# Optimization experiments

Hardware: AMD Instinct MI355X
Metric: run time of the kernel (lower is better)

The kernel has to match this reference:

```python
import math
import jax, jax.numpy as jnp
from jax import lax
import numpy as np

D_MODEL = 2048
BATCH = 8
SEQ = 2048
DEPTH = 4
DEC_BATCH = 32
DEC_SEQ = 64
PAST_LEN = 1024

CHUNK = 64
D_MIX = D_MODEL
A_HEADS = 4
A_HEAD_DIM = 128
A_WIDTH = A_HEADS * A_HEAD_DIM
IDX_HEADS = 16
IDX_DIM = 64
DSA_TOPK = 256
B_HEADS = 4
B_HEAD_DIM = 128
B_WIDTH = B_HEADS * B_HEAD_DIM
B_PREV_CHUNKS = 8
B_WIN = B_PREV_CHUNKS * CHUNK
REL_CLIP = 128
C_WIDTH = D_MIX - A_WIDTH - B_WIDTH
C_HEAD_DIM = 64
C_HEADS = C_WIDTH // C_HEAD_DIM
C_GROUPS = 4
C_STATE = 128
CONV_W = 4
CONV_DIM = C_WIDTH + 2 * C_GROUPS * C_STATE
D_FF = 4 * D_MODEL
ROPE_THETA = 500000.0
EPS = 1e-5

_COLS = (A_WIDTH, A_WIDTH, A_WIDTH, IDX_HEADS * IDX_DIM, IDX_DIM, IDX_HEADS,
         B_WIDTH, B_WIDTH, B_WIDTH,
         C_WIDTH, CONV_DIM, C_HEADS)
SPLIT_OFFSETS = tuple(int(v) for v in np.cumsum(_COLS)[:-1])
IN_COLS = int(sum(_COLS))


def rms_norm(x, w):
    x32 = x.astype(jnp.float32)
    y = x32 * lax.rsqrt(jnp.mean(x32 * x32, axis=-1, keepdims=True) + EPS)
    return y.astype(x.dtype) * w


def partial_rope(x, pos):
    d = x.shape[-1]
    rot = d // 4
    half = rot // 2
    inv = ROPE_THETA ** (-jnp.arange(half, dtype=jnp.float32) * 2.0 / rot)
    ang = pos.astype(jnp.float32)[:, None] * inv[None, :]
    cos = jnp.cos(ang)[None, :, None, :]
    sin = jnp.sin(ang)[None, :, None, :]
    x32 = x.astype(jnp.float32)
    x1, x2 = x32[..., :half], x32[..., half:rot]
    out = jnp.concatenate([x1 * cos - x2 * sin, x2 * cos + x1 * sin, x32[..., rot:]], axis=-1)
    return out.astype(x.dtype)


def dsa_select_attend(q, qi, wi, k, v, ki, limit, topk):
    S = k.shape[1]
    d = q.shape[-1]
    idx_logits = jnp.einsum('bqhd,bsd->bqhs', qi, ki).astype(jnp.float32) * IDX_DIM ** -0.5
    score = jnp.einsum('bqhs,bqh->bqs', jax.nn.relu(idx_logits), wi.astype(jnp.float32))
    admissible = jnp.arange(S) < limit
    score = jnp.where(admissible[None, None, :], score, -jnp.inf)
    _, sel = lax.top_k(score, topk)
    valid = sel < limit
    kg = jax.vmap(lambda kk, ii: kk[ii])(k, sel)
    vg = jax.vmap(lambda vv, ii: vv[ii])(v, sel)
    logits = jnp.einsum('bqhd,bqkhd->bhqk', q, kg).astype(jnp.float32) * d ** -0.5
    logits = jnp.where(valid[:, None, :, :], logits, -jnp.inf)
    p = jax.nn.softmax(logits, axis=-1).astype(v.dtype)
    return jnp.einsum('bhqk,bqkhd->bqhd', p, vg)


def dsa_prompt(q, qi, wi, k, v, ki):
    b, t = q.shape[:2]
    nc = t // CHUNK
    topk = min(DSA_TOPK, t // 4)

    def one_chunk(c):
        s0 = c * CHUNK
        sl = lambda a: lax.dynamic_slice_in_dim(a, s0, CHUNK, axis=1)
        return dsa_select_attend(sl(q), sl(qi), sl(wi), k, v, ki, s0 + CHUNK, topk)

    o = lax.map(one_chunk, jnp.arange(nc))
    return jnp.moveaxis(o, 0, 1).reshape(b, t, A_HEADS, A_HEAD_DIM)


def dsa_sample(q, qi, wi, k, v, ki):
    L = k.shape[1]
    topk = min(DSA_TOPK, L // 4)

    def one_seq(a):
        return dsa_select_attend(*[z[None] for z in a], L, topk)[0]

    return lax.map(one_seq, (q, qi, wi, k, v, ki))


def rel_bias(table, rel):
    return table[:, jnp.clip(rel, -REL_CLIP, REL_CLIP) + REL_CLIP]


def band_attn_prompt(q, k, v, table):
    b, t, h, d = q.shape
    nc = t // CHUNK
    nb = B_PREV_CHUNKS + 1
    qc = q.reshape(b, nc, CHUNK, h, d)
    pad = ((0, 0), (B_WIN, 0), (0, 0), (0, 0))
    kc = jnp.pad(k, pad).reshape(b, nc + B_PREV_CHUNKS, CHUNK, h, d)
    vc = jnp.pad(v, pad).reshape(b, nc + B_PREV_CHUNKS, CHUNK, h, d)
    band_idx = jnp.arange(nc)[:, None] + jnp.arange(nb)[None, :]
    kb = kc[:, band_idx].reshape(b, nc, nb * CHUNK, h, d)
    vb = vc[:, band_idx].reshape(b, nc, nb * CHUNK, h, d)
    j = jnp.arange(nb * CHUNK)
    rel = (B_WIN + jnp.arange(CHUNK))[:, None] - j[None, :]
    valid = (jnp.arange(nc)[:, None] * CHUNK - B_WIN + j[None, :]) >= 0
    logits = jnp.einsum('bcqhd,bckhd->bchqk', qc, kb).astype(jnp.float32) * d ** -0.5
    logits = logits + rel_bias(table, rel).astype(jnp.float32)[None, None]
    logits = jnp.where(valid[None, :, None, None, :], logits, -jnp.inf)
    p = jax.nn.softmax(logits, axis=-1).astype(v.dtype)
    o = jnp.einsum('bchqk,bckhd->bcqhd', p, vb)
    return o.reshape(b, t, h, d)


def band_attn_sample(q, k_new, v_new, k_buf, v_buf, table):
    t = q.shape[1]
    d = q.shape[-1]
    nbuf = k_buf.shape[1]
    k = jnp.concatenate([k_buf, k_new], axis=1)
    v = jnp.concatenate([v_buf, v_new], axis=1)
    rel = (nbuf + jnp.arange(t))[:, None] - jnp.arange(nbuf + t)[None, :]
    logits = jnp.einsum('bqhd,bkhd->bhqk', q, k).astype(jnp.float32) * d ** -0.5
    logits = logits + rel_bias(table, rel).astype(jnp.float32)[None]
    p = jax.nn.softmax(logits, axis=-1).astype(v.dtype)
    return jnp.einsum('bhqk,bkhd->bqhd', p, v)


def causal_dwconv(x, buf, w, bias):
    t = x.shape[1]
    xp = jnp.concatenate([buf, x], axis=1)
    y = bias + xp[:, 0:t] * w[0]
    for j in range(1, CONV_W):
        y = y + xp[:, j:j + t] * w[j]
    return y, xp[:, -(CONV_W - 1):]


def segsum(a):
    T = a.shape[-1]
    cs = jnp.cumsum(a, axis=-1)
    seg = cs[..., :, None] - cs[..., None, :]
    mask = jnp.tril(jnp.ones((T, T), dtype=bool))
    return jnp.where(mask, seg, -jnp.inf)


def ssd_scan(x, dt, a, bm, cm, h0, block):
    b, L, H, P = x.shape
    nc = L // block
    xd = (x * dt[..., None]).reshape(b, nc, block, H, P)
    ad = (dt * a).reshape(b, nc, block, H).transpose(0, 3, 1, 2)
    bm = bm.reshape(b, nc, block, H, -1)
    cm = cm.reshape(b, nc, block, H, -1)
    a_cs = jnp.cumsum(ad, axis=-1)
    decay_in = jnp.exp(segsum(ad))
    cb = jnp.einsum('bclhn,bcshn->bhcls', cm, bm)
    y_diag = jnp.einsum('bhcls,bcshp->bclhp', cb * decay_in, xd)
    decay_to_end = jnp.exp(a_cs[..., -1:] - a_cs)
    chunk_states = jnp.einsum('bclhn,bhcl,bclhp->bchpn', bm, decay_to_end, xd)
    states = jnp.concatenate([h0[:, None], chunk_states], axis=1)
    chunk_decay = jnp.exp(segsum(jnp.pad(a_cs[..., -1], ((0, 0), (0, 0), (1, 0)))))
    states = jnp.einsum('bhzc,bchpn->bzhpn', chunk_decay, states)
    h_in, h_last = states[:, :-1], states[:, -1]
    y_off = jnp.einsum('bclhn,bchpn,bhcl->bclhp', cm, h_in, jnp.exp(a_cs))
    return (y_diag + y_off).reshape(b, L, H, P), h_last


def ssd_mixer(z, xbc, dt_raw, conv_buf, h0, conv_w, conv_b, dt_bias, a_log, d_skip, gate_norm, block):
    f32 = jnp.float32
    b, t = z.shape[:2]
    xbc_c, new_buf = causal_dwconv(xbc, conv_buf, conv_w, conv_b)
    xbc_c = jax.nn.silu(xbc_c)
    xs, bs, cs = jnp.split(xbc_c, [C_WIDTH, C_WIDTH + C_GROUPS * C_STATE], axis=-1)
    rep = C_HEADS // C_GROUPS
    xs = xs.reshape(b, t, C_HEADS, C_HEAD_DIM).astype(f32)
    bs = jnp.repeat(bs.reshape(b, t, C_GROUPS, C_STATE).astype(f32), rep, axis=2)
    cs = jnp.repeat(cs.reshape(b, t, C_GROUPS, C_STATE).astype(f32), rep, axis=2)
    dt = jax.nn.softplus(dt_raw.astype(f32) + dt_bias.astype(f32))
    a = -jnp.exp(a_log.astype(f32))
    y, h_last = ssd_scan(xs, dt, a, bs, cs, h0.astype(f32), block)
    y = (y + d_skip.astype(f32)[:, None] * xs).reshape(b, t, C_WIDTH)
    g = (y * jax.nn.silu(z.astype(f32))).reshape(b, t, C_GROUPS, C_WIDTH // C_GROUPS)
    g = g * lax.rsqrt(jnp.mean(g * g, axis=-1, keepdims=True) + EPS)
    out = g.reshape(b, t, C_WIDTH).astype(z.dtype) * gate_norm
    return out, h_last.astype(z.dtype), new_buf


def trunk_layer(x, pos, lw, past):
    (norm1, w_in, w_out, b_rel, conv_w, conv_b, dt_bias, a_log, d_skip, gate_norm,
     norm2, w_up, w_down) = lw
    b, t, _ = x.shape
    h = rms_norm(x, norm1)
    proj = jnp.einsum('btd,de->bte', h, w_in)
    aq, ak, av, iq, ik, iw, bq, bk, bv, cz, cxbc, cdt = jnp.split(proj, SPLIT_OFFSETS, axis=-1)
    aq = partial_rope(aq.reshape(b, t, A_HEADS, A_HEAD_DIM), pos)
    ak = partial_rope(ak.reshape(b, t, A_HEADS, A_HEAD_DIM), pos)
    av = av.reshape(b, t, A_HEADS, A_HEAD_DIM)
    iq = partial_rope(iq.reshape(b, t, IDX_HEADS, IDX_DIM), pos)
    ik = partial_rope(ik.reshape(b, t, 1, IDX_DIM), pos)[:, :, 0]
    iw = iw * IDX_HEADS ** -0.5
    bq = bq.reshape(b, t, B_HEADS, B_HEAD_DIM)
    bk = bk.reshape(b, t, B_HEADS, B_HEAD_DIM)
    bv = bv.reshape(b, t, B_HEADS, B_HEAD_DIM)
    if past is None:
        o_a = dsa_prompt(aq, iq, iw, ak, av, ik)
        o_b = band_attn_prompt(bq, bk, bv, b_rel)
        conv_buf = jnp.zeros((b, CONV_W - 1, CONV_DIM), x.dtype)
        h0 = jnp.zeros((b, C_HEADS, C_HEAD_DIM, C_STATE), jnp.float32)
        block = CHUNK
        nkeep = min(B_WIN, t)
        b_k_rows, b_v_rows = bk[:, t - nkeep:], bv[:, t - nkeep:]
    else:
        pk, pv, pki, pbk, pbv, ph, pconv = past
        o_a = dsa_sample(aq, iq, iw,
                         jnp.concatenate([pk, ak], axis=1),
                         jnp.concatenate([pv, av], axis=1),
                         jnp.concatenate([pki, ik], axis=1))
        o_b = band_attn_sample(bq, bk, bv, pbk, pbv, b_rel)
        conv_buf, h0, block = pconv, ph, t
        b_k_rows, b_v_rows = bk, bv
    o_c, h_last, conv_new = ssd_mixer(cz, cxbc, cdt, conv_buf, h0, conv_w, conv_b,
                                      dt_bias, a_log, d_skip, gate_norm, block)
    mix = jnp.concatenate([o_a.reshape(b, t, A_WIDTH), o_b.reshape(b, t, B_WIDTH), o_c], axis=-1)
    x = x + jnp.einsum('bte,ed->btd', mix, w_out)
    u = jax.nn.relu(jnp.einsum('btd,df->btf', rms_norm(x, norm2), w_up))
    x = x + jnp.einsum('btf,fd->btd', jnp.square(u), w_down)
    return x, (ak, av, ik, b_k_rows, b_v_rows, h_last, conv_new)


def stack_states(states):
    return [jnp.stack([s[i] for s in states], axis=0) for i in range(7)]


def setup_inputs(seed: int = 0) -> dict:
    key = jax.random.key(seed)
    ks = jax.random.split(key, 24)
    f32 = jnp.float32
# ... rest of the reference not shown
```

## Files before the change

### kernel.hip

```cpp
#include <hip/hip_runtime.h>
#include <cstdio>
#include <cstdint>
#include <cstddef>
namespace pg8 {
#define PG8_LAS __attribute__((address_space(3)))
typedef unsigned short bf16_t;
typedef short bf16x8 __attribute__((ext_vector_type(8)));
typedef float f32x4 __attribute__((ext_vector_type(4)));
typedef unsigned u32x4 __attribute__((ext_vector_type(4)));
constexpr int BM = 256, BK = 64, HALF = 128, HTB = HALF * BK * 2  , STAGE_BYTES = 8 * HTB, NXCD = 8, WGM = 8;

__host__ __device__ __forceinline__ int lds_byte(int r, int c) { const int st = (r >> 4) * 2 + (c >> 5), rr = r & 15, cc = c & 31, ob = rr * 64 + cc * 2; return st * 1024 + (ob ^ (((ob >> 9) & 1) << 5)); }
__host__ __device__ __forceinline__ void stage_rc(int b, int& R, int& C) { const int st = b / 1024, sb = b % 1024, swz = sb ^ (((sb >> 9) & 1) << 5); R = (st >> 1) * 16 + swz / 64; C = (st & 1) * 32 + (swz % 64) / 2; }
__host__ __device__ __forceinline__ int perm32(int rho) { const int n = rho >> 4, i = rho & 15; return 8 * (i >> 2) + 4 * n + (i & 3); }

struct Unit { int pm, pn, kq; };
struct Gemm { const bf16_t* A; const bf16_t* Bt; int M, N, K, ld; };

struct StaticOrder {
    int nM, nN, nwg, G, c;
    __host__ __device__ void init(int M, int N, int G_, int c_) { nM = M / BM; nN = N / BM; nwg = nM * nN; G = G_; c = c_; }
    __host__ __device__ bool next(int i, Unit& u) const {
        const long L = (long)i * G + c; if (L >= nwg) return false;
        int wgid = (int)L; { const int q = nwg / NXCD, r = nwg % NXCD, xcd = wgid % NXCD, off = wgid / NXCD; wgid = (xcd < r ? xcd * (q + 1) : r * (q + 1) + (xcd - r) * q) + off; }
// ... 187 lines not shown
        if (!has_next) break;
#pragma unroll
        for (int a = 0; a < 2; ++a)
#pragma unroll
            for (int b = 0; b < 2; ++b)
#pragma unroll
                for (int m = 0; m < 4; ++m)
#pragma unroll
                    for (int n = 0; n < 2; ++n) acc[a][b][m][n] = (f32x4){0.f, 0.f, 0.f, 0.f};
        cur = nxt; cA = nA; cB = nB; ++ui;
        if constexpr (ALIGN_EPI) { if (wr == 1) PG8_BAR; }
    }
    PG8_WAIT_V(0);
    if constexpr (!ALIGN_EPI) { if (wr == 0) PG8_BAR; }
    PG8_BAR;
    if constexpr (Epi::AFTER_DRAIN) { E.fused(acc, cur, wr, wc, fr, fq, lds, wid, lane); S.done(cur); }
#undef PG8_SA
#undef PG8_SB
#undef PG8_STAGE
#undef PG8_LDA
#undef PG8_LDB
#undef PG8_MMA
#undef PG8_WAIT_V
#undef PG8_WAIT_L
#undef PG8_BAR
#undef PG8_SCHED
}
}

#define DI __device__ __forceinline__
#define LAS __attribute__((address_space(3)))
typedef unsigned short bf16;
typedef short bf16x8 __attribute__((ext_vector_type(8)));
typedef short s16x4 __attribute__((ext_vector_type(4)));
typedef short v4i16_t __attribute__((ext_vector_type(4)));
typedef float f32x4 __attribute__((ext_vector_type(4)));
typedef float f32x16 __attribute__((ext_vector_type(16)));
typedef unsigned u32x4 __attribute__((ext_vector_type(4)));
typedef unsigned u32x2 __attribute__((ext_vector_type(2)));
typedef float f32x2_t_ __attribute__((ext_vector_type(2)));

constexpr int DM = 2048, NB = 8, SEQ = 2048, DEPTH = 4, DBAT = 32, DSEQ = 64, PAST = 1024, BWIN = 512;
constexpr int NTP = NB * SEQ, NTS = DBAT * DSEQ, NTOK = NTP + NTS;
constexpr int INC = 7264, INP = 7424, DFF = 8192;
constexpr int C_AQ = 0, C_AK = 512, C_AV = 1024, C_IQ = 1536, C_IK = 2560, C_IW = 2624, C_BQ = 2640, C_BK = 3152, C_BV = 3664, C_CZ = 4176, C_XBC = 5200, C_DT = 7248;
constexpr float EPS = 1e-5f;
constexpr int NWAVES = 8, NTHR = 512;

constexpr size_t SZ_YP = (size_t)NTP * DM, SZ_YS = (size_t)NTS * DM;
constexpr size_t SZ_PAK = (size_t)DEPTH * NB * SEQ * 512, SZ_PKI = (size_t)DEPTH * NB * SEQ * 64, SZ_PBK = (size_t)DEPTH * NB * BWIN * 512;
constexpr size_t SZ_PSSM = (size_t)DEPTH * NB * 16 * 64 * 128, SZ_PCONV = (size_t)DEPTH * NB * 3 * 2048;
constexpr size_t SZ_SAK = (size_t)DEPTH * DBAT * DSEQ * 512, SZ_SKI = (size_t)DEPTH * DBAT * DSEQ * 64, SZ_SBK = SZ_SAK;
constexpr size_t SZ_SSSM = (size_t)DEPTH * DBAT * 16 * 64 * 128, SZ_SCONV = (size_t)DEPTH * DBAT * 3 * 2048;
constexpr size_t OFF_YP = 0, OFF_YS = OFF_YP + SZ_YP, OFF_P_AK = OFF_YS + SZ_YS, OFF_P_AV = OFF_P_AK + SZ_PAK, OFF_P_KI = OFF_P_AV + SZ_PAK,
                 OFF_P_BK = OFF_P_KI + SZ_PKI, OFF_P_BV = OFF_P_BK + SZ_PBK, OFF_P_SSM = OFF_P_BV + SZ_PBK, OFF_P_CONV = OFF_P_SSM + SZ_PSSM,
                 OFF_S_AK = OFF_P_CONV + SZ_PCONV, OFF_S_AV = OFF_S_AK + SZ_SAK, OFF_S_KI = OFF_S_AV + SZ_SAK, OFF_S_BK = OFF_S_KI + SZ_SKI,
                 OFF_S_BV = OFF_S_BK + SZ_SBK, OFF_S_SSM = OFF_S_BV + SZ_SBK, OFF_S_CONV = OFF_S_SSM + SZ_SSSM, OUT_TOTAL = OFF_S_CONV + SZ_SCONV;
static_assert(OUT_TOTAL == 165085184, "output size");

constexpr size_t MiB = 1u << 20;
constexpr size_t WS_CTL = 0, CTL_ZERO_BYTES = 1 * MiB;
constexpr size_t WS_ROPE = 1 * MiB;
constexpr size_t WS_W = 2 * MiB;
constexpr size_t W_IN_B = (size_t)INP * DM * 2, W_OUT_B = (size_t)DM * DM * 2, W_UP_B = (size_t)DFF * DM * 2, W_DN_B = (size_t)DM * DFF * 2, W_LAYER_B = W_IN_B + W_OUT_B + W_UP_B + W_DN_B;
static_assert(W_LAYER_B == 101 * MiB, "weights per layer");
constexpr size_t WS_X = WS_W + DEPTH * W_LAYER_B;
constexpr size_t WS_H = WS_X + (size_t)NTOK * DM * 4;
constexpr size_t WS_MIX = WS_H + (size_t)NTOK * DM * 2;
constexpr size_t WS_PU = WS_MIX + (size_t)NTOK * DM * 2;
constexpr size_t WS_XBC = WS_PU + (size_t)NTOK * DFF * 2;
constexpr size_t WS_G = WS_XBC + (size_t)NTOK * 2048 * 2;
constexpr size_t WS_DTS = WS_G + (size_t)NTOK * 1024 * 4;
constexpr size_t WS_CAK = WS_DTS + 2 * MiB;
constexpr size_t WS_CAV = WS_CAK + (size_t)DBAT * PAST * 512 * 2;
constexpr size_t WS_CBK = WS_CAV + (size_t)DBAT * PAST * 512 * 2;
constexpr size_t WS_CBV = WS_CBK + (size_t)DBAT * BWIN * 512 * 2;
constexpr size_t WS_CKI = WS_CBV + (size_t)DBAT * BWIN * 512 * 2;
constexpr size_t WS_SC = WS_CKI + (size_t)DBAT * PAST * 64 * 2;
constexpr size_t WS_END = WS_SC + (size_t)256 * 64 * 2048 * 4;
static_assert(WS_END == 1356 * MiB, "ws map");
constexpr int CW_BAR = 4096;
constexpr int CW_Q = 16384;

constexpr int RING_BYTES = 131072, LDSCTL_OFF = RING_BYTES, LDS_BYTES = 147456;
constexpr int ATT_SEL = 0;
constexpr int ATT_V = 16384, VSTR = 1088, ATT_END = ATT_V + 2 * 32 * VSTR;
constexpr int CSTR = 272, XSTR = 144, MSTR = 144, HSTR = 272;
constexpr int SSD_CS = 0, SSD_BS = SSD_CS + 64 * CSTR, SSD_XD = SSD_BS + 64 * CSTR, SSD_XDW = SSD_XD + 64 * XSTR, SSD_MS = SSD_XDW + 64 * XSTR,
              SSD_HS = SSD_MS + 64 * MSTR, SSD_VEC = SSD_HS + 2 * 64 * HSTR, SSD_Y = SSD_VEC + 1024, YSTR = 272, SSD_END = SSD_Y + 64 * YSTR;
static_assert(ATT_END <= RING_BYTES && SSD_END <= RING_BYTES, "phase scratch fits the ring region");

DI float bf2f(bf16 v) { return __uint_as_float(((unsigned)v) << 16); }
DI unsigned pk2(float lo, float hi) { return pg8::cvt_pk_bf16(lo, hi); }
DI bf16 f2bf(float f) { return (bf16)(pk2(f, 0.f) & 0xffffu); }
DI float wave_sum(float v) {
#pragma unroll
    for (int o = 1; o < 64; o <<= 1) v += __shfl_xor(v, o);
    return v;
}
DI f32x16 mfma32(bf16x8 a, bf16x8 b, f32x16 c) { return __builtin_amdgcn_mfma_f32_32x32x16_bf16(a, b, c, 0, 0, 0); }
DI int crow(int i, int hh) { return (i & 3) + 8 * (i >> 2) + 4 * hh; }
DI s16x4 tr_read(LAS unsigned char* p) { return __builtin_bit_cast(s16x4, __builtin_amdgcn_ds_read_tr16_b64_v4i16((LAS v4i16_t*)p)); }
DI bf16x8 trfrag(LAS unsigned char* tile, int stride, int k0, int c0, int lane) {
    const int i16 = lane & 15, qq = i16 >> 2, p = i16 & 3, g2 = (lane >> 4) & 1, hh = lane >> 5;
    LAS unsigned char* a = tile + (k0 + 8 * hh + qq) * stride + (c0 + 16 * g2 + 4 * p) * 2;
    const s16x4 lo = tr_read(a), hi = tr_read(a + 4 * stride);
    return __builtin_shufflevector(lo, hi, 0, 1, 2, 3, 4, 5, 6, 7);
}
DI void unpack8(u32x4 v, float (&f)[8]) {
#pragma unroll
    for (int i = 0; i < 4; ++i) { f[2 * i] = __uint_as_float(v[i] << 16); f[2 * i + 1] = __uint_as_float(v[i] & 0xffff0000u); }
}
DI u32x4 pack8(const float (&f)[8]) { u32x4 o; o.x = pk2(f[0], f[1]); o.y = pk2(f[2], f[3]); o.z = pk2(f[4], f[5]); o.w = pk2(f[6], f[7]); return o; }

#define XB_TMO      128
#define XB_XCNT(j)  (256  + 64 * (j))
#define XB_XSUB(j)  (1280 + 64 * (j))
#define XB_XGEN(j)  (2304 + 64 * (j))
#define XB_TOP      3328
#define XB_TOPGEN   3392
#define XCD_BAR_WORDS 3456
#define XB_SPIN_CAP (1u << 20)
DI unsigned xb_ld(unsigned* p)              { return __hip_atomic_load(p, __ATOMIC_RELAXED, __HIP_MEMORY_SCOPE_AGENT); }
DI unsigned xb_add(unsigned* p, unsigned v) { return __hip_atomic_fetch_add(p, v, __ATOMIC_RELAXED, __HIP_MEMORY_SCOPE_AGENT); }
DI unsigned xb_xcc_id() { return (unsigned)__builtin_amdgcn_s_getreg((3 << 11) | 20) & 0xFu; }
#define XB_SPIN(cond, bar) do { unsigned _sp = 0; while (cond) { __builtin_amdgcn_s_sleep(1); \
    if ((++_sp & 255u) == 0u) { if (xb_ld(&(bar)[XB_TMO])) break; if (_sp > XB_SPIN_CAP) { atomicAdd(&(bar)[XB_TMO], 1u); break; } } } } while (0)
struct XcdBarrier { unsigned* bar; unsigned x; volatile LAS unsigned* st; };
DI XcdBarrier xcd_barrier_post(unsigned* bar, volatile LAS unsigned* st) {
    XcdBarrier b; b.bar = bar; b.x = xb_xcc_id(); b.st = st;
    if (threadIdx.x == 0) (void)xb_add(&bar[XB_XCNT(b.x)], 1u);
    return b;
}
DI void xcd_barrier_complete(unsigned* bar, unsigned x, unsigned& nloc, unsigned& nx) {
    const unsigned G = gridDim.x * gridDim.y * gridDim.z;
    unsigned sum, cnt, mine, sp = 0u;
    for (;;) {
        sum = 0u; cnt = 0u; mine = 0u;
#pragma unroll
        for (unsigned j = 0; j < 16; ++j) { const unsigned c = xb_ld(&bar[XB_XCNT(j)]); sum += c; cnt += (c > 0u) ? 1u : 0u; mine = (j == x) ? c : mine; }
        if (sum == G) break;
        __builtin_amdgcn_s_sleep(1);
        if ((++sp & 255u) == 0u) { if (xb_ld(&bar[XB_TMO])) break; if (sp > XB_SPIN_CAP) { atomicAdd(&bar[XB_TMO], 1u); break; } }
    }
    nloc = mine > 0u ? mine : 1u; nx = cnt > 0u ? cnt : 1u;
}
DI void xcd_barrier(const XcdBarrier& b) {
    asm volatile("s_waitcnt vmcnt(0)" ::: "memory");
    __syncthreads();
    if (threadIdx.x == 0) {
        unsigned* bar = b.bar;
        __builtin_amdgcn_s_waitcnt(0);
        unsigned nloc = b.st[0], nx = b.st[1];
        if (nloc == 0u) { xcd_barrier_complete(bar, b.x, nloc, nx); b.st[0] = nloc; b.st[1] = nx; }
        const unsigned old = xb_add(&bar[XB_XSUB(b.x)], 1u);
        const unsigned gen = old / nloc;
        if (old + 1u == (gen + 1u) * nloc) {
            __builtin_amdgcn_fence(__ATOMIC_RELEASE, "agent");
            asm volatile("s_waitcnt vmcnt(0)" ::: "memory");
            const unsigned og = xb_add(&bar[XB_TOP], 1u);
            const unsigned tg = og / nx;
            if (og + 1u == (tg + 1u) * nx) xb_add(&bar[XB_TOPGEN], 1u);
            else XB_SPIN(xb_ld(&bar[XB_TOPGEN]) == tg, bar);
            __builtin_amdgcn_fence(__ATOMIC_ACQUIRE, "agent");
            xb_add(&bar[XB_XGEN(b.x)], 1u);
            asm volatile("s_waitcnt vmcnt(0)" ::: "memory");
        } else {
            XB_SPIN(xb_ld(&bar[XB_XGEN(b.x)]) == gen, bar);
            __builtin_amdgcn_fence(__ATOMIC_ACQUIRE, "agent");
// ... 126 lines not shown
    bool smp; int b, t, pos; m0_decode(r, smp, b, t, pos);
    float* out = C.out;
    float* o_ak = smp ? out + OFF_S_AK + ((size_t)(l * DBAT + b) * DSEQ + t) * 512 : out + OFF_P_AK + ((size_t)(l * NB + b) * SEQ + t) * 512;
    float* o_av = smp ? out + OFF_S_AV + ((size_t)(l * DBAT + b) * DSEQ + t) * 512 : out + OFF_P_AV + ((size_t)(l * NB + b) * SEQ + t) * 512;
    float* o_ki = smp ? out + OFF_S_KI + ((size_t)(l * DBAT + b) * DSEQ + t) * 64 : out + OFF_P_KI + ((size_t)(l * NB + b) * SEQ + t) * 64;
    float y1[2], y2[2];
    { const int h8 = lane >> 3, j = lane & 7; rope2(R.ra1, R.ra2, R.tA, y1, y2);
      bf16* p = P + (h8 < 4 ? C_AQ + h8 * 128 : C_AK + (h8 - 4) * 128) + 2 * j; *(unsigned*)p = pk2(y1[0], y1[1]); *(unsigned*)(p + 16) = pk2(y2[0], y2[1]);
      if (h8 >= 4) { float* o = o_ak + (h8 - 4) * 128 + 2 * j; *(f32x2_t_*)o = (f32x2_t_){y1[0], y1[1]}; *(f32x2_t_*)(o + 16) = (f32x2_t_){y2[0], y2[1]}; } }
    { const int h16 = lane >> 2, j = lane & 3; rope2(R.ri1, R.ri2, R.tI, y1, y2);
      bf16* p = P + C_IQ + h16 * 64 + 2 * j; *(unsigned*)p = pk2(y1[0], y1[1]); *(unsigned*)(p + 8) = pk2(y2[0], y2[1]); }
    if (lane < 4) { rope2(R.rk1, R.rk2, R.tI, y1, y2);
      bf16* p = P + C_IK + 2 * lane; *(unsigned*)p = pk2(y1[0], y1[1]); *(unsigned*)(p + 8) = pk2(y2[0], y2[1]);
      float* o = o_ki + 2 * lane; *(f32x2_t_*)o = (f32x2_t_){y1[0], y1[1]}; *(f32x2_t_*)(o + 8) = (f32x2_t_){y2[0], y2[1]}; }
    if (lane < 48) st8f(o_ak + (lane / 12) * 128 + 32 + (lane % 12) * 8, R.cak);
    st8f(o_av + lane * 8, R.cav);
    if (lane >= 8 && lane < 14) st8f(o_ki + 16 + (lane - 8) * 8, R.cik);
    if (smp || t >= SEQ - BWIN) {
        const size_t ro = smp ? ((size_t)(l * DBAT + b) * DSEQ + t) * 512 : ((size_t)(l * NB + b) * BWIN + (t - (SEQ - BWIN))) * 512;
        st8f(out + (smp ? OFF_S_BK : OFF_P_BK) + ro + lane * 8, R.cbk); st8f(out + (smp ? OFF_S_BV : OFF_P_BV) + ro + lane * 8, R.cbv);
    }
    if (lane < 16) { const float x = bf2f(R.dt) + A.in[15][l * 16 + lane]; ws_f(C, WS_DTS)[(size_t)r * 16 + lane] = x > 20.f ? x : log1pf(__expf(x)); }
    const int stt = smp ? DSEQ - 3 : SEQ - 3;
    float* o_conv = (t >= stt) ? (smp ? out + OFF_S_CONV + ((size_t)(l * DBAT + b) * 3 + (t - stt)) * 2048 : out + OFF_P_CONV + ((size_t)(l * NB + b) * 3 + (t - stt)) * 2048) : nullptr;
    bf16* xo = ws_bf(C, WS_XBC) + (size_t)r * 2048;
#pragma unroll
    for (int it = 0; it < 4; ++it) { const int ch = (lane + 64 * it) * 8;
        float acc[8], x[8];
        { const f32x4 b0 = *(const LAS f32x4*)(cbL + ch), b1 = *(const LAS f32x4*)(cbL + ch + 4); acc[0] = b0.x; acc[1] = b0.y; acc[2] = b0.z; acc[3] = b0.w; acc[4] = b1.x; acc[5] = b1.y; acc[6] = b1.z; acc[7] = b1.w; }
#pragma unroll
        for (int j = 0; j < 4; ++j) { unpack8(j < 3 ? wnd[j][it] : R.xb[it], x);
            const f32x4 w0 = *(const LAS f32x4*)(cwL + j * 2048 + ch), w1 = *(const LAS f32x4*)(cwL + j * 2048 + ch + 4);
            acc[0] += x[0] * w0.x; acc[1] += x[1] * w0.y; acc[2] += x[2] * w0.z; acc[3] += x[3] * w0.w; acc[4] += x[4] * w1.x; acc[5] += x[5] * w1.y; acc[6] += x[6] * w1.z; acc[7] += x[7] * w1.w; }
        if (o_conv) { ((f32x4*)(o_conv + ch))[0] = (f32x4){x[0], x[1], x[2], x[3]}; ((f32x4*)(o_conv + ch))[1] = (f32x4){x[4], x[5], x[6], x[7]}; }
#pragma unroll
        for (int k = 0; k < 8; ++k) acc[k] = acc[k] / (1.f + __expf(-acc[k]));
        *(u32x4*)(xo + ch) = pack8(acc);
        wnd[0][it] = wnd[1][it]; wnd[1][it] = wnd[2][it]; wnd[2][it] = R.xb[it];
        asm volatile("" ::: "memory");
    }
}
DI void cvt_f4(const float* src, bf16* dst, size_t n4, size_t gt, size_t ngt) {
    size_t i = gt;
    for (; i + 3 * ngt < n4; i += 4 * ngt) { f32x4 v[4];
#pragma unroll
        for (int k = 0; k < 4; ++k) v[k] = ((const f32x4*)src)[i + k * ngt];
#pragma unroll
        for (int k = 0; k < 4; ++k) { u32x2 o; o.x = pk2(v[k].x, v[k].y); o.y = pk2(v[k].z, v[k].w); ((u32x2*)dst)[i + k * ngt] = o; } }
    for (; i < n4; i += ngt) { const f32x4 v = ((const f32x4*)src)[i]; u32x2 o; o.x = pk2(v.x, v.y); o.y = pk2(v.z, v.w); ((u32x2*)dst)[i] = o; }
}
DI void m0_phase(const Ctx& C, const Args& A, int l) {
    LAS float* cwL = (LAS float*)C.lds; LAS float* cbL = cwL + 4 * 2048;
    { const float* cw = A.in[13] + (size_t)l * 4 * 2048; const float* cb = A.in[14] + (size_t)l * 2048;
      for (int i = C.tid; i < 2048; i += NTHR) ((LAS f32x4*)cwL)[i] = ((const f32x4*)cw)[i];
      for (int i = C.tid; i < 512; i += NTHR) ((LAS f32x4*)cbL)[i] = ((const f32x4*)cb)[i]; }
    __syncthreads();
    const int gw = C.bid * NWAVES + C.wave, NGW = C.G * NWAVES, per = (NTOK + NGW - 1) / NGW;
    const int r0 = gw * per, r1 = (r0 + per < NTOK) ? r0 + per : NTOK;
    if (r0 < r1) {
        u32x4 wnd[3][4]; M0Row cur, nxt;
        m0_load(C, r0, C.lane, cur); m0_window(C, A, l, r0, C.lane, wnd);
#pragma unroll 1
        for (int r = r0; r < r1; ++r) {
            if (r + 1 < r1) m0_load(C, r + 1, C.lane, nxt);
            if (r != r0) { bool smp; int b, t, pos; m0_decode(r, smp, b, t, pos); if (t == 0) m0_window(C, A, l, r, C.lane, wnd); }
            m0_process(C, A, l, r, C.lane, cur, wnd, cwL, cbL);
            cur = nxt;
        }
    }
    const size_t gt = (size_t)C.bid * NTHR + C.tid, ngt = (size_t)C.G * NTHR;
    cvt_f4(A.in[2] + (size_t)l * DBAT * PAST * 512, ws_bf(C, WS_CAK), (size_t)DBAT * PAST * 512 / 4, gt, ngt);
    cvt_f4(A.in[3] + (size_t)l * DBAT * PAST * 512, ws_bf(C, WS_CAV), (size_t)DBAT * PAST * 512 / 4, gt, ngt);
    cvt_f4(A.in[4] + (size_t)l * DBAT * PAST * 64, ws_bf(C, WS_CKI), (size_t)DBAT * PAST * 64 / 4, gt, ngt);
    cvt_f4(A.in[5] + (size_t)l * DBAT * BWIN * 512, ws_bf(C, WS_CBK), (size_t)DBAT * BWIN * 512 / 4, gt, ngt);
    cvt_f4(A.in[6] + (size_t)l * DBAT * BWIN * 512, ws_bf(C, WS_CBV), (size_t)DBAT * BWIN * 512 / 4, gt, ngt);
}

struct KVSrc { const bf16* k0; const bf16* v0; int s0; int n0; const bf16* k1; const bf16* v1; int s1; };
template <int MODE>
DI void attn_unit(const Ctx& C, const bf16* Qp, int qstride, const KVSrc& S, int tile_lo, int tile_hi, bf16* Op, int ostride) {
    int tid = C.tid, lane = C.lane; asm volatile("" : "+v"(tid), "+v"(lane));
    const int w = C.wave, r = lane & 31, hh = lane >> 5;
    const int head = w >> 1, q = (w & 1) * 32 + r;
    LAS unsigned char* Vs = C.lds + ATT_V;
    bf16x8 qf[8];
    { const bf16* qrow = Qp + (size_t)q * qstride + head * 128 + 8 * hh;
#pragma unroll
      for (int ks = 0; ks < 8; ++ks) qf[ks] = *(const bf16x8*)(qrow + 16 * ks); }
    f32x16 o[4];
#pragma unroll
    for (int d = 0; d < 4; ++d)
#pragma unroll
        for (int i = 0; i < 16; ++i) o[d][i] = 0.f;
    float m = -1e30f, lsum = 0.f;
    constexpr float SC2 = 0.08838834764831845f * 1.4426950408889634f;
    constexpr float L2E = 1.4426950408889634f;
    bf16x8 kf[8]; u32x4 vr[4];
#define ATT_KLOAD(tile_) do { const int key_ = (tile_) * 32 + r; const bf16* kp_ = (key_ < S.n0 ? S.k0 + (ptrdiff_t)key_ * S.s0 : S.k1 + (ptrdiff_t)(key_ - S.n0) * S.s1) + head * 128 + 8 * hh; \
        _Pragma("unroll") for (int ks_ = 0; ks_ < 8; ++ks_) kf[ks_] = *(const bf16x8*)(kp_ + 16 * ks_); } while (0)
#define ATT_VLOAD(tile_) do { _Pragma("unroll") for (int i_ = 0; i_ < 4; ++i_) { const int ci_ = tid + 512 * i_, row_ = ci_ >> 6, ch_ = ci_ & 63, key_ = (tile_) * 32 + row_; \
        const bf16* vp_ = key_ < S.n0 ? S.v0 + (ptrdiff_t)key_ * S.s0 : S.v1 + (ptrdiff_t)(key_ - S.n0) * S.s1; vr[i_] = *(const u32x4*)(vp_ + ch_ * 8); } } while (0)
#define ATT_VSTORE(buf_) do { _Pragma("unroll") for (int i_ = 0; i_ < 4; ++i_) { const int ci_ = tid + 512 * i_, row_ = ci_ >> 6, ch_ = ci_ & 63; \
        *(LAS u32x4*)(Vs + (buf_) * (32 * VSTR) + row_ * VSTR + ch_ * 16) = vr[i_]; } } while (0)
    ATT_KLOAD(tile_lo); ATT_VLOAD(tile_lo);
    __syncthreads();
    ATT_VSTORE(0);
    if (tile_lo + 1 < tile_hi) ATT_VLOAD(tile_lo + 1);
    __syncthreads();
    const int i16 = lane & 15;
    LAS unsigned char* vbase = Vs + (4 * hh + (i16 >> 2)) * VSTR + (head * 128 + 16 * ((lane >> 4) & 1) + 4 * (i16 & 3)) * 2;
    const LAS float* btab = (const LAS float*)(C.lds + ATT_SEL) + head * 257;
    const LAS unsigned* sel = (const LAS unsigned*)(C.lds + ATT_SEL) + q * 64;
#pragma unroll 1
    for (int tile = tile_lo; tile < tile_hi; ++tile) {
        const int cur = (tile - tile_lo) & 1;
        f32x16 s;
        if (MODE == 0) {
            const unsigned nwd = ~(sel[tile] >> (4 * hh));
#pragma unroll
            for (int i = 0; i < 16; ++i) { const int mb = ((int)(nwd << (31 - ((i & 3) + 8 * (i >> 2))))) >> 31; s[i] = __int_as_float(mb & (int)0xFF800000); }
        } else {
            if (tile <= 11) { const float bb = btab[256] * (L2E / SC2);
#pragma unroll
                for (int i = 0; i < 16; ++i) s[i] = bb;
            } else {
#pragma unroll
                for (int i = 0; i < 16; ++i) { int rel = BWIN + q - (tile * 32 + crow(i, hh)); rel = rel > 128 ? 128 : rel; s[i] = btab[rel + 128] * (L2E / SC2); }
            }
        }
#pragma unroll
        for (int ks = 0; ks < 8; ++ks) s = mfma32(kf[ks], qf[ks], s);
        if (tile + 1 < tile_hi) ATT_KLOAD(tile + 1);
        float mx = s[0];
#pragma unroll
        for (int i = 1; i < 16; ++i) mx = fmaxf(mx, s[i]);
        mx = fmaxf(mx, __shfl_xor(mx, 32)) * SC2;
        const bool need = mx > m + 8.0f;
        if (__any(need)) {
            const float mn = need ? mx : m, alpha = __builtin_amdgcn_exp2f(m - mn);
            lsum *= alpha; m = mn;
#pragma unroll
            for (int d = 0; d < 4; ++d)
#pragma unroll
                for (int i = 0; i < 16; ++i) o[d][i] *= alpha;
        }
        float rs = 0.f;
#pragma unroll
        for (int i = 0; i < 16; ++i) { s[i] = __builtin_amdgcn_exp2f(__builtin_fmaf(s[i], SC2, -m)); rs += s[i]; }
        rs += __shfl_xor(rs, 32);
        lsum += rs;
        bf16x8 pf[2];
#pragma unroll
        for (int s2 = 0; s2 < 2; ++s2) { u32x4 pk; pk.x = pk2(s[8 * s2], s[8 * s2 + 1]); pk.y = pk2(s[8 * s2 + 2], s[8 * s2 + 3]); pk.z = pk2(s[8 * s2 + 4], s[8 * s2 + 5]); pk.w = pk2(s[8 * s2 + 6], s[8 * s2 + 7]);
            pf[s2] = __builtin_bit_cast(bf16x8, pk); }
        LAS unsigned char* vb = vbase + cur * (32 * VSTR);
#pragma unroll
        for (int d = 0; d < 4; ++d)
#pragma unroll
            for (int s2 = 0; s2 < 2; ++s2) {
                const s16x4 lo = tr_read(vb + (16 * s2) * VSTR + d * 64), hi = tr_read(vb + (16 * s2 + 8) * VSTR + d * 64);
                const bf16x8 vt = __builtin_shufflevector(lo, hi, 0, 1, 2, 3, 4, 5, 6, 7);
                o[d] = mfma32(vt, pf[s2], o[d]);
            }
        if (tile + 1 < tile_hi) { ATT_VSTORE(cur ^ 1); if (tile + 2 < tile_hi) ATT_VLOAD(tile + 2); }
        __syncthreads();
    }
#undef ATT_KLOAD
#undef ATT_VLOAD
#undef ATT_VSTORE
    const float inv = 1.0f / lsum;
    bf16* orow = Op + (size_t)q * ostride + head * 128 + 4 * hh;
#pragma unroll
    for (int d = 0; d < 4; ++d)
#pragma unroll
        for (int g = 0; g < 4; ++g) { u32x2 p; p.x = pk2(o[d][4 * g] * inv, o[d][4 * g + 1] * inv); p.y = pk2(o[d][4 * g + 2] * inv, o[d][4 * g + 3] * inv);
            *(u32x2*)(orow + 32 * d + 8 * g) = p; }
}

DI unsigned fkey(float f) { const unsigned u = __float_as_uint(f); return (u & 0x80000000u) ? ~u : (u | 0x80000000u); }
template <int NR>
DI void topk_pair(const float* SCq  , LAS unsigned* SELa  , int NT, int r, int hh, int lane) {
    unsigned v[NR];
#pragma unroll
    for (int i = 0; i < NR; ++i) { const float f = (i < NT) ? SCq[i * 32 + r] : -INFINITY; v[i] = fkey(f); }
    unsigned T = 0u;
#pragma unroll 1
    for (int bit = 31; bit >= 8; --bit) {
        const unsigned cand = T | (1u << bit); unsigned cnt = 0u;
#pragma unroll
        for (int i = 0; i < NR; ++i) asm("v_cmp_ge_u32 vcc, %1, %2\n\tv_addc_co_u32 %0, vcc, 0, %0, vcc" : "+v"(cnt) : "v"(v[i]), "v"(cand) : "vcc");
        unsigned t0 = 0u, t1 = 0u;
#pragma unroll
        for (int b = 0; b < 7; ++b) { const unsigned long long mk = __ballot((cnt >> b) & 1u); t0 += (unsigned)__popc((unsigned)mk) << b; t1 += (unsigned)__popc((unsigned)(mk >> 32)) << b; }
        if ((hh ? t1 : t0) >= 256u) T = cand;
    }
#pragma unroll
    for (int i = 0; i < NR; ++i) { unsigned long long mk = __ballot(v[i] >= T); if (i >= NT) mk = 0ull;
        if (lane == 0) { SELa[i] = (unsigned)mk; SELa[64 + i] = (unsigned)(mk >> 32); } }
}
DI void dsa_unit(const Ctx& C, int l, int u) {
    int lane = C.lane; asm volatile("" : "+v"(lane));
    const int w = C.wave, r = lane & 31, hh = lane >> 5;
    const bf16* PROJ = ws_bf(C, WS_PU);
    int qrow0, NT, limit; KVSrc S; const bf16* ik0; const bf16* ik1; int iks0, ikn0;
    if (u < 256) { const int c = 31 - (u >> 3), b = u & 7; qrow0 = b * SEQ + c * 64; NT = 2 * (c + 1); limit = 64 * (c + 1);
        const bf16* base = PROJ + (size_t)(b * SEQ) * INP;
        S.k0 = base + C_AK; S.v0 = base + C_AV; S.s0 = INP; S.n0 = limit; S.k1 = S.k0; S.v1 = S.v0; S.s1 = INP;
        ik0 = base + C_IK; iks0 = INP; ikn0 = limit; ik1 = ik0;
    } else { const int b = u - 256; qrow0 = NTP + b * DSEQ; NT = (PAST + DSEQ) / 32; limit = PAST + DSEQ;
        const bf16* nb = PROJ + (size_t)qrow0 * INP;
        S.k0 = ws_bf(C, WS_CAK) + (size_t)b * PAST * 512; S.v0 = ws_bf(C, WS_CAV) + (size_t)b * PAST * 512; S.s0 = 512; S.n0 = PAST; S.k1 = nb + C_AK; S.v1 = nb + C_AV; S.s1 = INP;
        ik0 = ws_bf(C, WS_CKI) + (size_t)b * PAST * 64; iks0 = 64; ikn0 = PAST; ik1 = nb + C_IK;
    }
    float* SC = ws_f(C, WS_SC) + (size_t)C.bid * 64 * 2048;
    LAS unsigned* SEL = (LAS unsigned*)(C.lds + ATT_SEL);
    if (limit > 256) {
#ifndef REP_IDX
#define REP_IDX 1
#endif
#ifndef REP_TOPK
#define REP_TOPK 1
#endif
#ifndef REP_ATT
#define REP_ATT 1
#endif
#pragma unroll 1
    for (int pass = 0; pass < 2 * REP_IDX; ++pass) {
        bf16x8 af[2][4]; float wt[2][16];
#pragma unroll
        for (int np = 0; np < 2; ++np) { const int pp = (pass & 1) * 2 + np;
            const bf16* ap = PROJ + (size_t)(qrow0 + 8 * w + 2 * pp + (r >> 4)) * INP + C_IQ + (r & 15) * 64 + 8 * hh;
#pragma unroll
            for (int ks = 0; ks < 4; ++ks) af[np][ks] = *(const bf16x8*)(ap + 16 * ks);
#pragma unroll
            for (int i = 0; i < 16; ++i) { const int qi = 8 * w + 2 * pp + (i >> 3), hd = (i & 3) + 8 * ((i >> 2) & 1) + 4 * hh;
                wt[np][i] = bf2f(PROJ[(size_t)(qrow0 + qi) * INP + C_IW + hd]) * (0.25f * 0.125f); } }
        bf16x8 bk[4], bn[4];
#define IDX_LOAD(dst_, tile_) do { const int key_ = (tile_) * 32 + r; const bf16* kp_ = (key_ < ikn0 ? ik0 + (size_t)key_ * iks0 : ik1 + (size_t)(key_ - ikn0) * INP) + 8 * hh; \
            _Pragma("unroll") for (int ks_ = 0; ks_ < 4; ++ks_) dst_[ks_] = *(const bf16x8*)(kp_ + 16 * ks_); } while (0)
        IDX_LOAD(bn, 0);
#pragma unroll 1
        for (int tile = 0; tile < NT; ++tile) {
#pragma unroll
            for (int ks = 0; ks < 4; ++ks) bk[ks] = bn[ks];
            if (tile + 1 < NT) IDX_LOAD(bn, tile + 1);
#pragma unroll
            for (int np = 0; np < 2; ++np) {
                f32x16 acc;
#pragma unroll
                for (int i = 0; i < 16; ++i) acc[i] = 0.f;
#pragma unroll
                for (int ks = 0; ks < 4; ++ks) acc = mfma32(af[np][ks], bk[ks], acc);
// ... 291 lines not shown
```

Measured before the change: 10.25 ms.

## Stage attention K tiles through LDS and defer softmax row-sum reduction

Each thread used to issue its own strided global loads for its key rows straight into registers. Now the whole workgroup loads K tiles with coalesced loads into a double-buffered LDS region, alongside V, and each wave reads its fragments from LDS. The next tile's LDS store and global prefetch move to the top of the loop body. The cross-half row-sum shuffle is deferred to a single permlane32 swap after the loop, and the max exchange now runs only when a rescale is needed. V transposed reads are batched ahead of their MFMAs. The cost is about 10 KB more LDS (the budget grows to about 154 KB) and extra LDS traffic.

```diff
diff --git a/kernel.hip b/kernel.hip
--- a/kernel.hip
+++ b/kernel.hip
@@ -293,9 +293,9 @@
 constexpr int CW_BAR = 4096;
 constexpr int CW_Q = 16384;
 
-constexpr int RING_BYTES = 131072, LDSCTL_OFF = RING_BYTES, LDS_BYTES = 147456;
+constexpr int RING_BYTES = 155648, LDSCTL_OFF = RING_BYTES, LDS_BYTES = 157696;
 constexpr int ATT_SEL = 0;
-constexpr int ATT_V = 16384, VSTR = 1088, ATT_END = ATT_V + 2 * 32 * VSTR;
+constexpr int ATT_K = 16384, KSTR = 1040, ATT_V = ATT_K + 2 * 32 * KSTR, VSTR = 1088, ATT_END = ATT_V + 2 * 32 * VSTR;
 constexpr int CSTR = 272, XSTR = 144, MSTR = 144, HSTR = 272;
 constexpr int SSD_CS = 0, SSD_BS = SSD_CS + 64 * CSTR, SSD_XD = SSD_BS + 64 * CSTR, SSD_XDW = SSD_XD + 64 * XSTR, SSD_MS = SSD_XDW + 64 * XSTR,
               SSD_HS = SSD_MS + 64 * MSTR, SSD_VEC = SSD_HS + 2 * 64 * HSTR, SSD_Y = SSD_VEC + 1024, YSTR = 272, SSD_END = SSD_Y + 64 * YSTR;
@@ -588,7 +588,7 @@
     int tid = C.tid, lane = C.lane; asm volatile("" : "+v"(tid), "+v"(lane));
     const int w = C.wave, r = lane & 31, hh = lane >> 5;
     const int head = w >> 1, q = (w & 1) * 32 + r;
-    LAS unsigned char* Vs = C.lds + ATT_V;
+    LAS unsigned char* Ks = C.lds + ATT_K; LAS unsigned char* Vs = C.lds + ATT_V;
     bf16x8 qf[8];
     { const bf16* qrow = Qp + (size_t)q * qstride + head * 128 + 8 * hh;
 #pragma unroll
@@ -601,25 +601,26 @@
     float m = -1e30f, lsum = 0.f;
     constexpr float SC2 = 0.08838834764831845f * 1.4426950408889634f;
     constexpr float L2E = 1.4426950408889634f;
-    bf16x8 kf[8]; u32x4 vr[4];
-#define ATT_KLOAD(tile_) do { const int key_ = (tile_) * 32 + r; const bf16* kp_ = (key_ < S.n0 ? S.k0 + (ptrdiff_t)key_ * S.s0 : S.k1 + (ptrdiff_t)(key_ - S.n0) * S.s1) + head * 128 + 8 * hh; \
-        _Pragma("unroll") for (int ks_ = 0; ks_ < 8; ++ks_) kf[ks_] = *(const bf16x8*)(kp_ + 16 * ks_); } while (0)
-#define ATT_VLOAD(tile_) do { _Pragma("unroll") for (int i_ = 0; i_ < 4; ++i_) { const int ci_ = tid + 512 * i_, row_ = ci_ >> 6, ch_ = ci_ & 63, key_ = (tile_) * 32 + row_; \
-        const bf16* vp_ = key_ < S.n0 ? S.v0 + (ptrdiff_t)key_ * S.s0 : S.v1 + (ptrdiff_t)(key_ - S.n0) * S.s1; vr[i_] = *(const u32x4*)(vp_ + ch_ * 8); } } while (0)
-#define ATT_VSTORE(buf_) do { _Pragma("unroll") for (int i_ = 0; i_ < 4; ++i_) { const int ci_ = tid + 512 * i_, row_ = ci_ >> 6, ch_ = ci_ & 63; \
-        *(LAS u32x4*)(Vs + (buf_) * (32 * VSTR) + row_ * VSTR + ch_ * 16) = vr[i_]; } } while (0)
-    ATT_KLOAD(tile_lo); ATT_VLOAD(tile_lo);
+    u32x4 kr[4], vr[4];
+#define ATT_LOAD(tile_) do { _Pragma("unroll") for (int i_ = 0; i_ < 4; ++i_) { const int ci_ = tid + 512 * i_, row_ = ci_ >> 6, ch_ = ci_ & 63, key_ = (tile_) * 32 + row_; \
+        const ptrdiff_t off_ = key_ < S.n0 ? (ptrdiff_t)key_ * S.s0 : (ptrdiff_t)(key_ - S.n0) * S.s1; \
+        kr[i_] = *(const u32x4*)((key_ < S.n0 ? S.k0 : S.k1) + off_ + ch_ * 8); vr[i_] = *(const u32x4*)((key_ < S.n0 ? S.v0 : S.v1) + off_ + ch_ * 8); } } while (0)
+#define ATT_STORE(buf_) do { _Pragma("unroll") for (int i_ = 0; i_ < 4; ++i_) { const int ci_ = tid + 512 * i_, row_ = ci_ >> 6, ch_ = ci_ & 63; \
+        *(LAS u32x4*)(Ks + (buf_) * (32 * KSTR) + row_ * KSTR + ch_ * 16) = kr[i_]; *(LAS u32x4*)(Vs + (buf_) * (32 * VSTR) + row_ * VSTR + ch_ * 16) = vr[i_]; } } while (0)
+    ATT_LOAD(tile_lo);
     __syncthreads();
-    ATT_VSTORE(0);
-    if (tile_lo + 1 < tile_hi) ATT_VLOAD(tile_lo + 1);
+    ATT_STORE(0);
+    if (tile_lo + 1 < tile_hi) ATT_LOAD(tile_lo + 1);
     __syncthreads();
     const int i16 = lane & 15;
     LAS unsigned char* vbase = Vs + (4 * hh + (i16 >> 2)) * VSTR + (head * 128 + 16 * ((lane >> 4) & 1) + 4 * (i16 & 3)) * 2;
+    LAS unsigned char* kbase = Ks + r * KSTR + head * 256 + hh * 16;
     const LAS float* btab = (const LAS float*)(C.lds + ATT_SEL) + head * 257;
     const LAS unsigned* sel = (const LAS unsigned*)(C.lds + ATT_SEL) + q * 64;
 #pragma unroll 1
     for (int tile = tile_lo; tile < tile_hi; ++tile) {
         const int cur = (tile - tile_lo) & 1;
+        if (tile + 1 < tile_hi) { ATT_STORE(cur ^ 1); if (tile + 2 < tile_hi) ATT_LOAD(tile + 2); }
         f32x16 s;
         if (MODE == 0) {
             const unsigned nwd = ~(sel[tile] >> (4 * hh));
@@ -634,46 +635,49 @@
                 for (int i = 0; i < 16; ++i) { int rel = BWIN + q - (tile * 32 + crow(i, hh)); rel = rel > 128 ? 128 : rel; s[i] = btab[rel + 128] * (L2E / SC2); }
             }
         }
-#pragma unroll
-        for (int ks = 0; ks < 8; ++ks) s = mfma32(kf[ks], qf[ks], s);
-        if (tile + 1 < tile_hi) ATT_KLOAD(tile + 1);
+        { bf16x8 kf[8]; LAS unsigned char* kb = kbase + cur * (32 * KSTR);
+#pragma unroll
+          for (int ks = 0; ks < 8; ++ks) kf[ks] = *(const LAS bf16x8*)(kb + ks * 32);
+#pragma unroll
+          for (int ks = 0; ks < 8; ++ks) s = mfma32(kf[ks], qf[ks], s); }
         float mx = s[0];
 #pragma unroll
         for (int i = 1; i < 16; ++i) mx = fmaxf(mx, s[i]);
-        mx = fmaxf(mx, __shfl_xor(mx, 32)) * SC2;
-        const bool need = mx > m + 8.0f;
-        if (__any(need)) {
-            const float mn = need ? mx : m, alpha = __builtin_amdgcn_exp2f(m - mn);
+        mx *= SC2;
+        if (__any(mx > m + 8.0f)) {
+            const auto rr = __builtin_amdgcn_permlane32_swap(__float_as_uint(mx), __float_as_uint(mx), false, false);
+            const float mxs = fmaxf(__uint_as_float(rr[0]), __uint_as_float(rr[1]));
+            const float mn = (mxs > m + 8.0f) ? mxs : m, alpha = __builtin_amdgcn_exp2f(m - mn);
             lsum *= alpha; m = mn;
 #pragma unroll
             for (int d = 0; d < 4; ++d)
 #pragma unroll
                 for (int i = 0; i < 16; ++i) o[d][i] *= alpha;
         }
-        float rs = 0.f;
-#pragma unroll
-        for (int i = 0; i < 16; ++i) { s[i] = __builtin_amdgcn_exp2f(__builtin_fmaf(s[i], SC2, -m)); rs += s[i]; }
-        rs += __shfl_xor(rs, 32);
-        lsum += rs;
+#pragma unroll
+        for (int i = 0; i < 16; ++i) { s[i] = __builtin_amdgcn_exp2f(__builtin_fmaf(s[i], SC2, -m)); lsum += s[i]; }
         bf16x8 pf[2];
 #pragma unroll
         for (int s2 = 0; s2 < 2; ++s2) { u32x4 pk; pk.x = pk2(s[8 * s2], s[8 * s2 + 1]); pk.y = pk2(s[8 * s2 + 2], s[8 * s2 + 3]); pk.z = pk2(s[8 * s2 + 4], s[8 * s2 + 5]); pk.w = pk2(s[8 * s2 + 6], s[8 * s2 + 7]);
             pf[s2] = __builtin_bit_cast(bf16x8, pk); }
         LAS unsigned char* vb = vbase + cur * (32 * VSTR);
 #pragma unroll
-        for (int d = 0; d < 4; ++d)
-#pragma unroll
-            for (int s2 = 0; s2 < 2; ++s2) {
-                const s16x4 lo = tr_read(vb + (16 * s2) * VSTR + d * 64), hi = tr_read(vb + (16 * s2 + 8) * VSTR + d * 64);
-                const bf16x8 vt = __builtin_shufflevector(lo, hi, 0, 1, 2, 3, 4, 5, 6, 7);
-                o[d] = mfma32(vt, pf[s2], o[d]);
-            }
-        if (tile + 1 < tile_hi) { ATT_VSTORE(cur ^ 1); if (tile + 2 < tile_hi) ATT_VLOAD(tile + 2); }
+        for (int dh = 0; dh < 2; ++dh) {
+            s16x4 lo[2][2], hi[2][2];
+#pragma unroll
+            for (int d2 = 0; d2 < 2; ++d2)
+#pragma unroll
+                for (int s2 = 0; s2 < 2; ++s2) { lo[d2][s2] = tr_read(vb + (16 * s2) * VSTR + (2 * dh + d2) * 64); hi[d2][s2] = tr_read(vb + (16 * s2 + 8) * VSTR + (2 * dh + d2) * 64); }
+#pragma unroll
+            for (int d2 = 0; d2 < 2; ++d2)
+#pragma unroll
+                for (int s2 = 0; s2 < 2; ++s2) { const bf16x8 vt = __builtin_shufflevector(lo[d2][s2], hi[d2][s2], 0, 1, 2, 3, 4, 5, 6, 7); o[2 * dh + d2] = mfma32(vt, pf[s2], o[2 * dh + d2]); }
+        }
         __syncthreads();
     }
-#undef ATT_KLOAD
-#undef ATT_VLOAD
-#undef ATT_VSTORE
+#undef ATT_LOAD
+#undef ATT_STORE
+    { const auto rr = __builtin_amdgcn_permlane32_swap(__float_as_uint(lsum), __float_as_uint(lsum), false, false); lsum = __uint_as_float(rr[0]) + __uint_as_float(rr[1]); }
     const float inv = 1.0f / lsum;
     bf16* orow = Op + (size_t)q * ostride + head * 128 + 4 * hh;
 #pragma unroll
```

New measurement: 10.11 ms. About the same (-1.4%).
